# Optimization experiments

Measured on AMD Instinct MI355X. Metric: run time of the kernel, lower is better.

The kernel has to match this reference:

```python
"""Hybrid bidirectional encoder trunk: DEPTH pre-norm residual layers, each with a
Griffin-style gated parallel token-mixing sub-layer (four mixers on one shared
RMS-normalised input) followed by a squared-ReLU MLP, then a final RMSNorm.

Token mixers (each 4 heads, 256 of the 1024 mixing channels):
  A: global grouped-query attention, per-head RMS-normed q/k, 2-D axial rotary
     (row = t // GRID_W on the first half of each head, column = t % GRID_W on the
     second half), swept in 128-query blocks.
  B: 2-D neighbourhood attention over the token grid, min(8, ROWS) x 16 clamped
     window, keys/values gathered per 128-query row-block, learned per-head
     2-D relative-offset bias.
  C: windowed grouped-query attention (|t - s| <= 128) with ALiBi distance
     penalty and a learned per-head sink logit, in banded 128-blocks.
  D: multi-head latent attention (low-rank q and kv compression, decoupled
     shared rotary key), swept in 128-query blocks.
Input  x: (BATCH, SEQ, D_MODEL) float32.  Output: (BATCH, SEQ, D_MODEL).
"""
import jax, jax.numpy as jnp
from jax import lax
import numpy as np

D_MODEL = 1024
BATCH = 2
SEQ = 16384
DEPTH = 2

GRID_W = 64
HEAD_DIM = 64
QB = 128
N_BRANCH = 4
BRANCH_W = 256
A_HEADS = 4
A_KV_HEADS = 2
B_HEADS = 4
NA_ROWS = 8
NA_COLS = 16
C_HEADS = 4
C_KV_HEADS = 2
WINDOW = 128
D_HEADS = 4
MLA_Q_RANK = 192
MLA_KV_RANK = 128
MLA_NOPE = 64
MLA_ROPE = 32
MLA_V = 64
D_FF = 4 * D_MODEL
ROPE_THETA = 10000.0
EPS = 1e-6

IN_SPLITS = (
    A_HEADS * HEAD_DIM, A_KV_HEADS * HEAD_DIM, A_KV_HEADS * HEAD_DIM,
    B_HEADS * HEAD_DIM, B_HEADS * HEAD_DIM, B_HEADS * HEAD_DIM,
    C_HEADS * HEAD_DIM, C_KV_HEADS * HEAD_DIM, C_KV_HEADS * HEAD_DIM,
    MLA_Q_RANK, MLA_KV_RANK, MLA_ROPE,
)
IN_W = sum(IN_SPLITS)


def rms_norm(x, g):
    x32 = x.astype(jnp.float32)
    y = x32 * lax.rsqrt(jnp.mean(x32 * x32, axis=-1, keepdims=True) + EPS)
    return y.astype(x.dtype) * g


def rope(x, pos):
    """Rotate-half rotary on the last dim of x (B, S, ..., d) with positions pos (S,)."""
    d = x.shape[-1]
    half = d // 2
    inv = jnp.power(ROPE_THETA, -jnp.arange(half, dtype=jnp.float32) / half)
    ang = pos.astype(jnp.float32)[:, None] * inv
    ang = ang.reshape((ang.shape[0],) + (1,) * (x.ndim - 3) + (half,))
    c, s = jnp.cos(ang).astype(x.dtype), jnp.sin(ang).astype(x.dtype)
    x1, x2 = x[..., :half], x[..., half:]
    return jnp.concatenate([x1 * c - x2 * s, x2 * c + x1 * s], axis=-1)


def axial_rope(x, row, col):
    half = x.shape[-1] // 2
    return jnp.concatenate([rope(x[..., :half], row), rope(x[..., half:], col)], axis=-1)


def global_attention(q, k, v, scale):
    """q (B,S,Hk,G,dq), k (B,S,Hk,dq), v (B,S,Hk,dv) -> (B,S,Hk*G*dv), 128-query blocks."""
    B, S, Hk, G, dq = q.shape
    nb = S // QB
    qb = q.reshape(B, nb, QB, Hk, G, dq).transpose(1, 0, 2, 3, 4, 5)

    def one(qblk):
        s = jnp.einsum('bqkgd,bskd->bkgqs', qblk, k).astype(jnp.float32) * scale
        p = jax.nn.softmax(s, axis=-1).astype(v.dtype)
        return jnp.einsum('bkgqs,bskd->bqkgd', p, v)

    o = lax.map(one, qb)
    return o.transpose(1, 0, 2, 3, 4, 5).reshape(B, S, Hk * G * v.shape[-1])


def neighbourhood_attention(q, k, v, rel_bias):
    """q,k,v (B,S,H,hd); rel_bias (H, 2*NA_ROWS-1, 2*NA_COLS-1) -> (B,S,H*hd)."""
    B, S, H, hd = q.shape
    rows = S // GRID_W
    wr, wc = min(NA_ROWS, rows), NA_COLS
    nk = wr * wc
    t = jnp.arange(S, dtype=jnp.int32)
    r, c = t // GRID_W, t % GRID_W
    rs = jnp.clip(r - wr // 2, 0, rows - wr)
    cs = jnp.clip(c - wc // 2, 0, GRID_W - wc)
    kr = rs[:, None] + jnp.arange(wr, dtype=jnp.int32)
    kc = cs[:, None] + jnp.arange(wc, dtype=jnp.int32)
    idx = (kr[:, :, None] * GRID_W + kc[:, None, :]).reshape(S, nk)
    dr = kr - r[:, None] + (NA_ROWS - 1)
    dc = kc - c[:, None] + (NA_COLS - 1)
    bidx = (dr[:, :, None] * (2 * NA_COLS - 1) + dc[:, None, :]).reshape(S, nk)
    table = rel_bias.reshape(H, -1).astype(jnp.float32)
    nb = S // QB
    qb = q.reshape(B, nb, QB, H, hd).transpose(1, 0, 2, 3, 4)
    scale = hd ** -0.5

    def one(args):
        qblk, ib, bb = args
        kg, vg = k[:, ib], v[:, ib]
        s = jnp.einsum('bqhd,bqkhd->bhqk', qblk, kg).astype(jnp.float32) * scale
        s = s + table[:, bb][None]
        p = jax.nn.softmax(s, axis=-1).astype(v.dtype)
        return jnp.einsum('bhqk,bqkhd->bqhd', p, vg)

    o = lax.map(one, (qb, idx.reshape(nb, QB, nk), bidx.reshape(nb, QB, nk)))
    return o.transpose(1, 0, 2, 3, 4).reshape(B, S, H * hd)


def window_sink_attention(q, k, v, sink):
    """q (B,S,Hk,G,hd), k/v (B,S,Hk,hd), sink (Hk*G,) -> (B,S,Hk*G*hd)."""
    B, S, Hk, G, hd = q.shape
    nb = S // QB
    qb = q.reshape(B, nb, QB, Hk, G, hd)

    def bands(a):
        ap = jnp.pad(a, ((0, 0), (QB, QB), (0, 0), (0, 0))).reshape(B, nb + 2, QB, Hk, a.shape[-1])
        return jnp.concatenate([ap[:, :-2], ap[:, 1:-1], ap[:, 2:]], axis=2)

    kb, vb = bands(k), bands(v)
    s = jnp.einsum('bnqkgd,bnskd->bnkgqs', qb, kb).astype(jnp.float32) * (hd ** -0.5)
    i = jnp.arange(QB, dtype=jnp.int32)
    l = jnp.arange(3 * QB, dtype=jnp.int32)
    diff = i[:, None] - l[None, :] + QB
    kpos = (jnp.arange(nb, dtype=jnp.int32)[:, None] - 1) * QB + l[None, :]
    mask = (jnp.abs(diff) <= WINDOW)[None] & ((kpos >= 0) & (kpos < S))[:, None, :]
    slopes = jnp.exp2(-8.0 * jnp.arange(1, Hk * G + 1, dtype=jnp.float32) / (Hk * G))
    alibi = -slopes.reshape(Hk, G)[:, :, None, None] * jnp.abs(diff).astype(jnp.float32)
    s = jnp.where(mask[None, :, None, None], s + alibi, -jnp.inf)
    sk = jnp.broadcast_to(sink.reshape(Hk, G)[:, :, None, None].astype(jnp.float32), s.shape[:-1] + (1,))
    p = jax.nn.softmax(jnp.concatenate([s, sk], axis=-1), axis=-1)[..., :-1].astype(v.dtype)
    o = jnp.einsum('bnkgqs,bnskd->bnqkgd', p, vb)
    return o.reshape(B, S, Hk * G * hd)


def setup_inputs(seed: int = 0) -> dict:
    key = jax.random.key(seed)
    ks = jax.random.split(key, 24)

    def nrm(k, shape, scale):
        return jax.random.normal(k, shape, jnp.float32) * scale

    D = D_MODEL
    return {
        "x": nrm(ks[0], (BATCH, SEQ, D), 1.0),
        "norm1_g": 1.0 + nrm(ks[1], (DEPTH, D), 0.05),
        "w_in": nrm(ks[2], (DEPTH, D, IN_W), D ** -0.5),
        "w_gate": nrm(ks[3], (DEPTH, D, N_BRANCH * D), D ** -0.5),
        "b_gate": nrm(ks[4], (DEPTH, N_BRANCH * D), 0.1),
        "a_q_norm_g": 1.0 + nrm(ks[5], (DEPTH, HEAD_DIM), 0.05),
        "a_k_norm_g": 1.0 + nrm(ks[6], (DEPTH, HEAD_DIM), 0.05),
        "b_rel_bias": nrm(ks[7], (DEPTH, B_HEADS, 2 * NA_ROWS - 1, 2 * NA_COLS - 1), 0.5),
        "c_sink": nrm(ks[8], (DEPTH, C_HEADS), 0.5),
        "d_q_norm_g": 1.0 + nrm(ks[9], (DEPTH, MLA_Q_RANK), 0.05),
        "d_kv_norm_g": 1.0 + nrm(ks[10], (DEPTH, MLA_KV_RANK), 0.05),
        "d_w_uq": nrm(ks[11], (DEPTH, MLA_Q_RANK, D_HEADS * (MLA_NOPE + MLA_ROPE)), MLA_Q_RANK ** -0.5),
        "d_w_ukv": nrm(ks[12], (DEPTH, MLA_KV_RANK, D_HEADS * (MLA_NOPE + MLA_V)), MLA_KV_RANK ** -0.5),
        "w_branch": nrm(ks[13], (DEPTH, N_BRANCH, BRANCH_W, D), BRANCH_W ** -0.5),
        "w_o": nrm(ks[14], (DEPTH, D, D), D ** -0.5),
        "norm2_g": 1.0 + nrm(ks[15], (DEPTH, D), 0.05),
        "w_ff1": nrm(ks[16], (DEPTH, D, D_FF), D ** -0.5),
        "w_ff2": nrm(ks[17], (DEPTH, D_FF, D), D_FF ** -0.5),
        "final_g": 1.0 + nrm(ks[18], (D,), 0.05),
    }


def reference(x, norm1_g, w_in, w_gate, b_gate, a_q_norm_g, a_k_norm_g, b_rel_bias,
              c_sink, d_q_norm_g, d_kv_norm_g, d_w_uq, d_w_ukv, w_branch, w_o,
              norm2_g, w_ff1, w_ff2, final_g):
    B, S, D = x.shape
    t = jnp.arange(S, dtype=jnp.int32)
    row, col = t // GRID_W, t % GRID_W
    cuts = np.cumsum(IN_SPLITS)[:-1].tolist()
    for l in range(DEPTH):
        h = rms_norm(x, norm1_g[l])
        (aq, ak, av, bq, bk, bv, cq, ck, cv,
         c_q, c_kv, k_rope) = jnp.split(h @ w_in[l], cuts, axis=-1)

        aq = rms_norm(aq.reshape(B, S, A_HEADS, HEAD_DIM), a_q_norm_g[l])
        ak = rms_norm(ak.reshape(B, S, A_KV_HEADS, HEAD_DIM), a_k_norm_g[l])
        aq = axial_rope(aq.reshape(B, S, A_KV_HEADS, A_HEADS // A_KV_HEADS, HEAD_DIM), row, col)
        ak = axial_rope(ak, row, col)
        o_a = global_attention(aq, ak, av.reshape(B, S, A_KV_HEADS, HEAD_DIM), HEAD_DIM ** -0.5)

        o_b = neighbourhood_attention(bq.reshape(B, S, B_HEADS, HEAD_DIM),
                                      bk.reshape(B, S, B_HEADS, HEAD_DIM),
                                      bv.reshape(B, S, B_HEADS, HEAD_DIM), b_rel_bias[l])

        o_c = window_sink_attention(cq.reshape(B, S, C_KV_HEADS, C_HEADS // C_KV_HEADS, HEAD_DIM),
                                    ck.reshape(B, S, C_KV_HEADS, HEAD_DIM),
                                    cv.reshape(B, S, C_KV_HEADS, HEAD_DIM), c_sink[l])

        qd = (rms_norm(c_q, d_q_norm_g[l]) @ d_w_uq[l]).reshape(B, S, D_HEADS, MLA_NOPE + MLA_ROPE)
        q_nope, q_rot = qd[..., :MLA_NOPE], rope(qd[..., MLA_NOPE:], t)
        kvd = (rms_norm(c_kv, d_kv_norm_g[l]) @ d_w_ukv[l]).reshape(B, S, D_HEADS, MLA_NOPE + MLA_V)
        k_nope, vd = kvd[..., :MLA_NOPE], kvd[..., MLA_NOPE:]
        k_rot = jnp.broadcast_to(rope(k_rope[:, :, None, :], t), (B, S, D_HEADS, MLA_ROPE))
        qd = jnp.concatenate([q_nope, q_rot], axis=-1)[:, :, :, None, :]
        kd = jnp.concatenate([k_nope, k_rot], axis=-1)
        o_d = global_attention(qd, kd, vd, (MLA_NOPE + MLA_ROPE) ** -0.5)

        br = jnp.stack([o_a, o_b, o_c, o_d], axis=2)
        y = jnp.einsum('bsnc,ncd->bsnd', br, w_branch[l])
        g = jax.nn.sigmoid(h @ w_gate[l] + b_gate[l]).reshape(B, S, N_BRANCH, D)
        x = x + jnp.sum(g * y, axis=2) @ w_o[l]

        h2 = rms_norm(x, norm2_g[l])
        x = x + jnp.square(jax.nn.relu(h2 @ w_ff1[l])) @ w_ff2[l]
    return rms_norm(x, final_g)
```

## Files before the change

kernel.hip:

```cpp
#include <hip/hip_runtime.h>
#include <hip/hip_cooperative_groups.h>
#include <cstdio>
#include <cstdint>
namespace cg = cooperative_groups;

#ifndef PROBE_DUP
#define PROBE_DUP 0
#endif
#ifndef MK_PER_PHASE
#define MK_PER_PHASE 0
#endif

namespace pg8 {
#define PG8_LAS __attribute__((address_space(3)))
typedef unsigned short bf16_t;
typedef short bf16x8 __attribute__((ext_vector_type(8)));
typedef float f32x4 __attribute__((ext_vector_type(4)));
typedef float f32x2 __attribute__((ext_vector_type(2)));
typedef unsigned u32x4 __attribute__((ext_vector_type(4)));
typedef unsigned u32x2 __attribute__((ext_vector_type(2)));
constexpr int BM = 256, BK = 64, HALF = 128, HTB = HALF * BK * 2, STAGE_BYTES = 8 * HTB, NXCD = 8, WGM = 8;

__host__ __device__ __forceinline__ int lds_byte(int r, int c) { const int st = (r >> 4) * 2 + (c >> 5), rr = r & 15, cc = c & 31, ob = rr * 64 + cc * 2; return st * 1024 + (ob ^ (((ob >> 9) & 1) << 5)); }
__host__ __device__ __forceinline__ void stage_rc(int b, int& R, int& C) { const int st = b / 1024, sb = b % 1024, swz = sb ^ (((sb >> 9) & 1) << 5); R = (st >> 1) * 16 + swz / 64; C = (st & 1) * 32 + (swz % 64) / 2; }
// ... 33 lines not shown
                        for (int e = 0; e < 4; ++e) { float a = fmaxf(v0[e], 0.f), b = fmaxf(v1[e], 0.f); v0[e] = a * a; v1[e] = b * b; } }
                    u32x4 w; w.x = cvt_pk_bf16(v0[0], v0[1]); w.y = cvt_pk_bf16(v0[2], v0[3]); w.z = cvt_pk_bf16(v1[0], v1[1]); w.w = cvt_pk_bf16(v1[2], v1[3]);
                    *(u32x4*)(rowp + bj * HALF) = w; } }
    }
};
struct EpiMerge {
    static constexpr bool PERM = true;
    const bf16_t* Y; const float* bg; bf16_t* Z;
    __device__ __forceinline__ void operator()(const f32x4 (&acc)[2][2][4][2], const Unit& u, int wr, int wc, int fr, int fq) const {
        const int row0 = u.pm * BM + wr * 64 + fr, dcol = u.pn * 64 + 16 * wc + 4 * fq;
        f32x4 bv[2][2];
#pragma unroll
        for (int bj = 0; bj < 2; ++bj)
#pragma unroll
            for (int n = 0; n < 2; ++n) bv[bj][n] = *(const f32x4*)(bg + (2 * bj + n) * 1024 + dcol);
#pragma unroll
        for (int ai = 0; ai < 2; ++ai)
#pragma unroll
            for (int m = 0; m < 4; ++m) { const size_t r = (size_t)(row0 + ai * HALF + m * 16);
                const bf16_t* yp = Y + r * 4096 + dcol;
                f32x4 z = (f32x4){0.f, 0.f, 0.f, 0.f};
#pragma unroll
                for (int bj = 0; bj < 2; ++bj)
#pragma unroll
                    for (int n = 0; n < 2; ++n) { const u32x2 yw = *(const u32x2*)(yp + (2 * bj + n) * 1024);
                        const f32x4 y = (f32x4){bf_lo(yw.x), bf_hi(yw.x), bf_lo(yw.y), bf_hi(yw.y)};
                        const f32x4 a = acc[ai][bj][m][n] + bv[bj][n];
#pragma unroll
                        for (int e = 0; e < 4; ++e) z[e] += __builtin_amdgcn_rcpf(1.f + __builtin_amdgcn_exp2f(a[e] * -1.4426950408889634f)) * y[e]; }
                u32x2 w; w.x = cvt_pk_bf16(z[0], z[1]); w.y = cvt_pk_bf16(z[2], z[3]);
                *(u32x2*)(Z + r * 1024 + dcol) = w; }
    }
};
struct EpiRes {
    static constexpr bool PERM = false;
    const float* base; float* out; int ldc;
    __device__ __forceinline__ void operator()(const f32x4 (&acc)[2][2][4][2], const Unit& u, int wr, int wc, int fr, int fq) const {
        const int row0 = u.pm * BM + wr * 64 + fr, col0 = u.pn * BM + wc * 32 + 4 * fq;
#pragma unroll
        for (int ai = 0; ai < 2; ++ai)
#pragma unroll
            for (int m = 0; m < 4; ++m) { const size_t off = (size_t)(row0 + ai * HALF + m * 16) * ldc + col0;
#pragma unroll
                for (int bj = 0; bj < 2; ++bj)
#pragma unroll
                    for (int n = 0; n < 2; ++n) { const f32x4 b = *(const f32x4*)(base + off + bj * HALF + n * 16); *(f32x4*)(out + off + bj * HALF + n * 16) = b + acc[ai][bj][m][n]; } }
    }
};

template <class Epi, bool ALIGN_EPI>
__device__ __forceinline__ void gemm_phase(PG8_LAS unsigned char* lds, const Gemm g, const StaticOrder& S, const Epi& E) {
    int tid = threadIdx.x; asm volatile("" : "+v"(tid));
    const int wid = __builtin_amdgcn_readfirstlane(tid >> 6), lane = tid & 63, wr = wid >> 2, wc = wid & 3, fr = lane & 15, fq = lane >> 4;
    const int K = g.K, nt = K / BK;
    unsigned voffA[2], voffB[2];
#pragma unroll
    for (int i = 0; i < 2; ++i) { int R, C; stage_rc(tid * 16 + i * 8192, R, C); const int Rb = Epi::PERM ? ((R & ~31) + perm32(R & 31)) : R;
        voffA[i] = (unsigned)(R * g.lda + C) * 2u; voffB[i] = (unsigned)(Rb * g.ldb + C) * 2u; }
    const size_t kstep = (size_t)(BK * 2);
    const size_t hstepA = (size_t)HALF * g.lda * 2, hstepB = (size_t)HALF * g.ldb * 2;
    const size_t tstepA = 2 * hstepA, tstepB = 2 * hstepB;
    const unsigned ldsw = (unsigned)wid * 1024u;
    const int aoff = lds_byte(wr * 64 + fr, fq * 8), boff = lds_byte(wc * 32 + fr, fq * 8);
#define PG8_SA(b, h) (((b) * 2 + (h)) * HTB)
#define PG8_SB(b, h) ((4 + (b) * 2 + (h)) * HTB)
#define PG8_STAGE(bufoff, gbase, voff) do { _Pragma("unroll") for (int _i = 0; _i < 2; ++_i) \
        __builtin_amdgcn_global_load_lds((const unsigned*)((const char*)(gbase) + (voff)[_i]), (PG8_LAS unsigned*)(lds + (bufoff) + ldsw + _i * 8192), 16, 0, 0); } while (0)
#define PG8_LDA(dst, b, h) do { _Pragma("unroll") for (int m = 0; m < 4; ++m) _Pragma("unroll") for (int k = 0; k < 2; ++k) dst[m][k] = *(const PG8_LAS bf16x8*)(lds + PG8_SA(b, h) + aoff + m * 2048 + k * 1024); } while (0)
#define PG8_LDB(dst, b, h) do { _Pragma("unroll") for (int n = 0; n < 2; ++n) _Pragma("unroll") for (int k = 0; k < 2; ++k) dst[n][k] = *(const PG8_LAS bf16x8*)(lds + PG8_SB(b, h) + boff + n * 2048 + k * 1024); } while (0)
#define PG8_MMA(ai, bj, At, Bt) do { __builtin_amdgcn_s_setprio(1); _Pragma("unroll") for (int m = 0; m < 4; ++m) _Pragma("unroll") for (int n = 0; n < 2; ++n) _Pragma("unroll") for (int k = 0; k < 2; ++k) \
        acc[ai][bj][m][n] = __builtin_amdgcn_mfma_f32_16x16x32_bf16(Bt[n][k], At[m][k], acc[ai][bj][m][n], 0, 0, 0); __builtin_amdgcn_s_setprio(0); } while (0)
#define PG8_WAIT_V(n) asm volatile("s_waitcnt vmcnt(" #n ")" ::: "memory")
#define PG8_WAIT_L(n) asm volatile("s_waitcnt lgkmcnt(" #n ")" ::: "memory")
#define PG8_BAR __builtin_amdgcn_s_barrier()
#define PG8_SCHED __builtin_amdgcn_sched_barrier(0)
#define PG8_APTR(uu) ((const char*)g.A + (size_t)(uu).pm * tstepA + (size_t)((uu).pn >> g.a_shift) * (size_t)g.a_zoff * 2)
    Unit cur, nxt; int ui = 0;
    if (!S.next(0, cur)) return;
    f32x4 acc[2][2][4][2];
// ... 39 lines not shown
#pragma unroll
                for (int m = 0; m < 4; ++m)
#pragma unroll
                    for (int n = 0; n < 2; ++n) acc[a][b][m][n] = (f32x4){0.f, 0.f, 0.f, 0.f};
        cur = nxt; cA = nA; cB = nB; ++ui;
        if constexpr (ALIGN_EPI) { if (wr == 1) PG8_BAR; }
    }
    PG8_WAIT_V(0);
    if constexpr (!ALIGN_EPI) { if (wr == 0) PG8_BAR; }
    PG8_BAR;
#undef PG8_SA
#undef PG8_SB
#undef PG8_STAGE
#undef PG8_LDA
#undef PG8_LDB
#undef PG8_MMA
#undef PG8_WAIT_V
#undef PG8_WAIT_L
#undef PG8_BAR
#undef PG8_SCHED
#undef PG8_APTR
}
}

namespace att {
typedef unsigned short bf16_t;
typedef short bf16x8 __attribute__((ext_vector_type(8)));
typedef short s16x4 __attribute__((ext_vector_type(4)));
typedef float f32x16 __attribute__((ext_vector_type(16)));
typedef float f32x4 __attribute__((ext_vector_type(4)));
typedef unsigned u32x4 __attribute__((ext_vector_type(4)));
typedef unsigned u32x2 __attribute__((ext_vector_type(2)));
constexpr int SHM_V = 8192, SHM_K = 16384;
constexpr int OFF_V = 0, OFF_K = 2 * SHM_V, OFF_WS = OFF_K + 2 * SHM_K, OFF_TAB = OFF_WS + 2048, OFF_OST = OFF_TAB + 2048, LDS_BYTES = OFF_OST + 8 * 4096;
constexpr float LOG2E = 1.4426950408889634f;
constexpr float THR2 = 8.f * LOG2E;
#define SBAR() __builtin_amdgcn_sched_barrier(0)
__device__ __forceinline__ int crow(int r, int hi) { return (r & 3) + 8 * (r >> 2) + 4 * hi; }
__device__ __forceinline__ unsigned cvtpk(float lo, float hi) { unsigned r; asm volatile("v_cvt_pk_bf16_f32 %0, %1, %2" : "=v"(r) : "v"(lo), "v"(hi)); return r; }
__device__ __forceinline__ float bf_lo(unsigned w) { return __uint_as_float(w << 16); }
__device__ __forceinline__ float bf_hi(unsigned w) { return __uint_as_float(w & 0xffff0000u); }

struct UnitP {
    const bf16_t* Q; const bf16_t* K; const bf16_t* V; bf16_t* O;
    const bf16_t* K2;
    int ldq, ldk, ldv, ldo;
    int t_lo, nt;
    int q0;
    float cscale;
    float slope2, sink2;
    const float* cosT; const float* sinT;
};

template <int DQK> __device__ __forceinline__ int kaddr(int row, int chunk) {
    if (DQK == 64) return row * 128 + ((chunk ^ ((row >> 1) & 7)) << 4);
    else return row * 256 + ((chunk ^ (row & 15)) << 4);
}
__device__ __forceinline__ int v_st(int k, int c) { const int kk = (k & ~0xC) | ((k & 4) << 1) | ((k & 8) >> 1); return ((kk >> 3) * 2 + (c >> 5)) * 512 + ((kk & 7) * 32 + (c & 31)) * 2; }
__device__ __forceinline__ int v_rd_base(int lane) { return ((lane & 3) << 3) | (((lane >> 2) & 3) << 6) | (((lane >> 4) & 1) << 5) | (((lane >> 5) & 1) << 8); }
constexpr int v_rd_off(int d0, int ks, int half) { return d0 * 512 + ks * 2048 + half * 1024; }
template <int OFF> __device__ __forceinline__ s16x4 tr_read(int vb) { s16x4 r; asm volatile("ds_read_b64_tr_b16 %0, %1 offset:%2" : "=&v"(r) : "v"(vb), "i"(OFF) : "memory"); return r; }
template <int D0> __device__ __forceinline__ void pv_one(f32x16& od, int vb, bf16x8 pa0, bf16x8 pa1, bf16x8 pa2, bf16x8 pa3) {
    const s16x4 l0 = tr_read<v_rd_off(D0, 0, 0)>(vb), h0 = tr_read<v_rd_off(D0, 0, 1)>(vb), l1 = tr_read<v_rd_off(D0, 1, 0)>(vb), h1 = tr_read<v_rd_off(D0, 1, 1)>(vb);
    const s16x4 l2 = tr_read<v_rd_off(D0, 2, 0)>(vb), h2 = tr_read<v_rd_off(D0, 2, 1)>(vb), l3 = tr_read<v_rd_off(D0, 3, 0)>(vb), h3 = tr_read<v_rd_off(D0, 3, 1)>(vb);
    asm volatile("s_waitcnt lgkmcnt(0)" ::: "memory"); SBAR();
#define PK(L, H) (bf16x8){L[0], L[1], L[2], L[3], H[0], H[1], H[2], H[3]}
    od = __builtin_amdgcn_mfma_f32_32x32x16_bf16(pa0, PK(l0, h0), od, 0, 0, 0);
// ... 196 lines not shown
    SLOAD(SO, T0 + 1); if (2 < NT) SLOAD(SE, T0 + 2);
    SWAIT(); SWRITE(1, SO); __syncthreads();
    for (int j = 1; j + 1 < NT; j += 2) {
        SBAR(); QKT(pB0, pB1, K_lds + SHM_K, T0 + j);
        FSM(pA0, pA1, alA); SBAR();
        SLOAD(SO, T0 + j + 2); SBAR();
        PVT(vb0); PSM(pB0, pB1, alB);
        __syncthreads(); SWAIT(); SWRITE(0, SE);
        RESC2(alB); __syncthreads();
        SBAR(); QKT(pA0, pA1, K_lds, T0 + j + 1);
        FSM(pB0, pB1, alB); SBAR();
        if (j + 3 < NT) SLOAD(SE, T0 + j + 3); SBAR();
        PVT(vb0 + SHM_V); PSM(pA0, pA1, alA);
        __syncthreads(); SWAIT(); SWRITE(1, SO);
        RESC2(alA); __syncthreads();
    }
    SBAR(); QKT(pB0, pB1, K_lds + SHM_K, T0 + NT - 1);
    FSM(pA0, pA1, alA); SBAR();
    PVT(vb0); PSM(pB0, pB1, alB);
    __syncthreads(); RESC2(alB);
    FSM(pB0, pB1, alB); SBAR();
    PVT(vb0 + SHM_V);
    float rli[16];
    if (FAST) {
#pragma unroll
        for (int r = 0; r < 16; ++r) rli[r] = __builtin_amdgcn_rcpf(ol[r]);
    } else {
        if (MODE == 3) l_reg += __builtin_amdgcn_exp2f(P.sink2 - m_reg);
        if (hi == 0) li_l[r32] = l_reg; asm volatile("s_waitcnt lgkmcnt(0)" ::: "memory");
#pragma unroll
        for (int r = 0; r < 16; ++r) rli[r] = __builtin_amdgcn_rcpf(li_l[crow(r, hi)]);
    }
    bf16_t* Ow = P.O + (size_t)(wid * 32) * P.ldo;
    { char* stg = lds + OFF_OST + wid * 4096;
#pragma unroll
      for (int r = 0; r < 16; ++r) { const int orow = crow(r, hi);
#pragma unroll
        for (int d0 = 0; d0 < 2; ++d0) { const unsigned w = cvtpk(o[d0][r] * rli[r], 0.f); *(bf16_t*)(stg + (orow * 64 + d0 * 32 + r32) * 2) = (bf16_t)(w & 0xffffu); } }
      asm volatile("s_waitcnt lgkmcnt(0)" ::: "memory");
#pragma unroll
      for (int i = 0; i < 4; ++i) { const int row = i * 8 + (lane >> 3), ch = lane & 7; const u32x4 v = *(const u32x4*)(stg + row * 128 + ch * 16); *(u32x4*)(Ow + (size_t)row * P.ldo + ch * 8) = v; } }
#undef QKT
#undef PSM
#undef FSM
#undef PVT
#undef RESC2
    __syncthreads();
#undef SLOAD
#undef SWRITE
#undef SWAIT
#undef RESC
#undef FIX
}
#undef SBAR
}

typedef unsigned short bf16;
typedef float f32x4 __attribute__((ext_vector_type(4)));
typedef unsigned u32x4 __attribute__((ext_vector_type(4)));
typedef unsigned u32x2 __attribute__((ext_vector_type(2)));
#define LAS __attribute__((address_space(3)))

constexpr int T_TOK = 32768, SEQ = 16384, DM = 1024, FF = 4096, INW = 2144, INWP = 2304, DEPTH = 2;
constexpr float EPS = 1e-6f;
constexpr size_t MiB = 1u << 20;
constexpr size_t WS_COS = 1 * MiB, WS_SIN = 2 * MiB, WS_W = 4 * MiB, W_LAYER = 34 * MiB;
constexpr size_t WO_IN = 0, WO_G = WO_IN + (size_t)INWP * 1024 * 2, WO_D = WO_G + (size_t)4096 * 1024 * 2, WO_B = WO_D + (size_t)1024 * 384 * 2,
                 WO_O = WO_B + (size_t)4096 * 256 * 2, WO_1 = WO_O + (size_t)1024 * 1024 * 2, WO_2 = WO_1 + (size_t)4096 * 1024 * 2, WO_END = WO_2 + (size_t)4096 * 1024 * 2;
static_assert(WO_END <= W_LAYER, "weight map");
constexpr size_t WS_H = 72 * MiB, WS_BR = 136 * MiB, WS_BIG = 200 * MiB, WS_END = 456 * MiB;
constexpr size_t BIG_QKV = 0, BIG_DA = 144 * MiB, BIG_DX = 168 * MiB, BIG_KR = 232 * MiB;
constexpr int LDS_TOTAL = 147456;

#ifndef EN_MASK
// ... 142 lines not shown
        const double fs[13] = {1.0 / 1.5511210043330986e25, -1.0 / 2.5852016738884978e22, 1.0 / 5.109094217170944e19, -1.0 / 1.21645100408832e17, 1.0 / 3.55687428096e14,
                               -1.0 / 1.307674368e12, 1.0 / 6.2270208e9, -1.0 / 3.99168e7, 1.0 / 3.6288e5, -1.0 / 5.04e3, 1.0 / 1.2e2, -1.0 / 6.0, 1.0};
        const double fc[13] = {-1.0 / 6.204484017332394e23, 1.0 / 1.1240007277776077e21, -1.0 / 2.43290200817664e18, 1.0 / 6.402373705728e15, -1.0 / 2.0922789888e13,
                               1.0 / 8.71782912e10, -1.0 / 4.790016e8, 1.0 / 3.6288e6, -1.0 / 4.032e4, 1.0 / 7.2e2, -1.0 / 2.4e1, 1.0 / 2.0, -1.0};
#pragma unroll
        for (int q = 0; q < 13; ++q) { sp = __builtin_fma(sp, r2, fs[q]); cp = __builtin_fma(cp, r2, fc[q]); }
        cosT[idx] = (float)(-cp); sinT[idx] = (float)(sp * rr);
    }
}

__device__ __forceinline__ void phase_norm(const float* __restrict__ x, const float* __restrict__ g, bf16* __restrict__ out, int gw, int NGW, int lane) {
    asm volatile("" : "+v"(lane)); asm volatile("" : "+s"(gw));
    f32x4 gv[4];
#pragma unroll
    for (int j = 0; j < 4; ++j) gv[j] = ((const f32x4*)g)[lane + 64 * j];
    for (int m = gw; m < T_TOK; m += 2 * NGW) {
        const int m2 = m + NGW;
        const f32x4* xr = (const f32x4*)(x + (size_t)m * DM) + lane;
        const f32x4* xr2 = (const f32x4*)(x + (size_t)(m2 < T_TOK ? m2 : m) * DM) + lane;
        f32x4 v[4], w[4]; float s = 0.f, s2 = 0.f;
#pragma unroll
        for (int j = 0; j < 4; ++j) { v[j] = xr[64 * j]; w[j] = xr2[64 * j]; }
#pragma unroll
        for (int j = 0; j < 4; ++j) { s += (v[j].x * v[j].x + v[j].y * v[j].y) + (v[j].z * v[j].z + v[j].w * v[j].w); s2 += (w[j].x * w[j].x + w[j].y * w[j].y) + (w[j].z * w[j].z + w[j].w * w[j].w); }
        const float rstd = 1.0f / sqrtf(wave_sum(s) * (1.f / DM) + EPS), rstd2 = 1.0f / sqrtf(wave_sum(s2) * (1.f / DM) + EPS);
        u32x2* o8 = (u32x2*)(out + (size_t)m * DM) + lane;
#pragma unroll
        for (int j = 0; j < 4; ++j) { u32x2 q; q.x = pk2(v[j].x * rstd * gv[j].x, v[j].y * rstd * gv[j].y); q.y = pk2(v[j].z * rstd * gv[j].z, v[j].w * rstd * gv[j].w); o8[64 * j] = q; }
        if (m2 < T_TOK) { u32x2* o82 = (u32x2*)(out + (size_t)m2 * DM) + lane;
#pragma unroll
            for (int j = 0; j < 4; ++j) { u32x2 q; q.x = pk2(w[j].x * rstd2 * gv[j].x, w[j].y * rstd2 * gv[j].y); q.y = pk2(w[j].z * rstd2 * gv[j].z, w[j].w * rstd2 * gv[j].w); o82[64 * j] = q; } }
    }
}
__device__ __forceinline__ void phase_final_norm(float* x, const float* g, int gw, int NGW, int lane) {
    asm volatile("" : "+v"(lane)); asm volatile("" : "+s"(gw));
    f32x4 gv[4];
#pragma unroll
    for (int j = 0; j < 4; ++j) gv[j] = ((const f32x4*)g)[lane + 64 * j];
    for (int m = gw; m < T_TOK; m += NGW) {
        f32x4* xr = (f32x4*)(x + (size_t)m * DM) + lane;
        f32x4 v[4]; float s = 0.f;
#pragma unroll
        for (int j = 0; j < 4; ++j) { v[j] = xr[64 * j]; s += (v[j].x * v[j].x + v[j].y * v[j].y) + (v[j].z * v[j].z + v[j].w * v[j].w); }
        const float rstd = 1.0f / sqrtf(wave_sum(s) * (1.f / DM) + EPS);
#pragma unroll
        for (int j = 0; j < 4; ++j) xr[64 * j] = v[j] * rstd * gv[j];
    }
}

__device__ __forceinline__ void phase_prep(const Params& kp, LAS unsigned char* lds, int l, int gw, int NGW, int lane) {
    asm volatile("" : "+v"(lane)); asm volatile("" : "+s"(gw));
    unsigned char* const ws_ = PWS();
    bf16* QKV = (bf16*)(ws_ + WS_BIG + BIG_QKV); bf16* DA = (bf16*)(ws_ + WS_BIG + BIG_DA); bf16* KR = (bf16*)(ws_ + WS_BIG + BIG_KR);
    const float* cosT = (const float*)(ws_ + WS_COS); const float* sinT = (const float*)(ws_ + WS_SIN);
    const float* gq = PIN(5) + l * 64; const float* gk = PIN(6) + l * 64; const float* gdq = PIN(9) + l * 192; const float* gdkv = PIN(10) + l * 128;
    const int m16 = lane & 15;
    const f32x4 gq4 = *(const f32x4*)(gq + m16 * 4), gk4 = *(const f32x4*)(gk + m16 * 4);
    const f32x4 gdq4 = lane < 48 ? *(const f32x4*)(gdq + lane * 4) : (f32x4){0.f, 0.f, 0.f, 0.f};
    const f32x4 gdkv4 = lane < 32 ? *(const f32x4*)(gdkv + lane * 4) : (f32x4){0.f, 0.f, 0.f, 0.f};
    const float CA = 0.125f * 1.4426950408889634f;
    for (int t = gw; t < T_TOK; t += NGW) {
        bf16* row = QKV + (size_t)t * INWP;
        const int tin = t & (SEQ - 1), prow = tin >> 6, pcol = tin & 63;
        const int blk = m16 >> 3, i0 = (m16 & 7) * 4, ti = i0 & 15; const bool isx2 = i0 >= 16;
        const int posA = blk ? pcol : prow;
        const u32x2 wq = *(const u32x2*)(row + 4 * lane);
        const u32x2 wk = lane < 32 ? *(const u32x2*)(row + 256 + 4 * lane) : (u32x2){0u, 0u};
        const u32x2 wcq = lane < 48 ? *(const u32x2*)(row + 1792 + 4 * lane) : (u32x2){0u, 0u};
        const u32x2 wckv = lane < 32 ? *(const u32x2*)(row + 1984 + 4 * lane) : (u32x2){0u, 0u};
        const u32x2 wkr = lane < 8 ? *(const u32x2*)(row + 2112 + 4 * lane) : (u32x2){0u, 0u};
        const f32x4 cA = *(const f32x4*)(cosT + posA * 16 + ti), sA = *(const f32x4*)(sinT + posA * 16 + ti);
        const f32x4 cD = *(const f32x4*)(cosT + tin * 16 + ti), sD = *(const f32x4*)(sinT + tin * 16 + ti);
#pragma unroll
        for (int pass = 0; pass < 2; ++pass) {
            const bool act = (pass == 0) || (lane < 32);
            bf16* ptr = row + pass * 256 + 4 * lane;
            const u32x2 w = pass == 0 ? wq : wk;
            float x[4] = {bflo(w.x), bfhi(w.x), bflo(w.y), bfhi(w.y)};
            float ss = (x[0] * x[0] + x[1] * x[1]) + (x[2] * x[2] + x[3] * x[3]);
// ... 47 lines not shown
      const float bound2 = 8.f * gq * gk * L2E * 1.02f;
      nomaxA = __builtin_amdgcn_readfirstlane(bound2 <= 40.f ? 1 : 0) != 0; }
    if (AEN(0)) for (int u = u0; u < u1; ++u) { const int bh = u >> 6, qb = u & 63, b = bh >> 2, h = bh & 3; const size_t r0 = (size_t)b * SEQ;
        P.Q = QKV + (r0 + qb * 256) * INWP + h * 64; P.K = QKV + r0 * INWP + 256 + (h >> 1) * 64; P.V = QKV + r0 * INWP + 384 + (h >> 1) * 64; P.O = BR + (r0 + qb * 256) * 1024 + h * 64;
        P.ldq = INWP; P.ldk = INWP; P.ldv = INWP; P.ldo = 1024; P.t_lo = 0; P.nt = 256; P.q0 = qb * 256;
        if (nomaxA) att::attn_unit<0, true>(P, ldsg); else att::attn_unit<0, false>(P, ldsg); }
    if (AEN(1)) for (int u = u0; u < u1; ++u) { const int bh = u >> 6, qb = u & 63, b = bh >> 2, h = bh & 3; const size_t r0 = (size_t)b * SEQ;
        P.Q = DX + (r0 + qb * 256) * 1024 + h * 96; P.K = DX + r0 * 1024 + 384 + h * 128; P.V = DX + r0 * 1024 + 384 + h * 128 + 64; P.K2 = KR + r0 * 32; P.O = BR + (r0 + qb * 256) * 1024 + 768 + h * 64;
        P.ldq = 1024; P.ldk = 1024; P.ldv = 1024; P.ldo = 1024; P.t_lo = 0; P.nt = 256; P.q0 = qb * 256; P.cscale = 0.10206207261596575f * L2E;
        att::attn_unit<1>(P, ldsg); }
    if (AEN(3)) for (int u = u0; u < u1; ++u) { const int bh = u >> 6, qb = u & 63, b = bh >> 2, h = bh & 3; const size_t r0 = (size_t)b * SEQ;
        P.Q = QKV + (r0 + qb * 256) * INWP + 1280 + h * 64; P.K = QKV + r0 * INWP + 1536 + (h >> 1) * 64; P.V = QKV + r0 * INWP + 1664 + (h >> 1) * 64; P.O = BR + (r0 + qb * 256) * 1024 + 512 + h * 64;
        P.ldq = INWP; P.ldk = INWP; P.ldv = INWP; P.ldo = 1024; P.q0 = qb * 256;
        int lo = qb * 4 - 2, hi = qb * 4 + 6; lo = lo < 0 ? 0 : lo; hi = hi > 256 ? 256 : hi; P.t_lo = lo; P.nt = hi - lo;
        P.cscale = 0.125f * L2E; P.slope2 = __builtin_amdgcn_exp2f(-2.f * (float)(h + 1)) * L2E; P.sink2 = PIN(8)[l * 4 + h] * L2E;
        att::attn_unit<3>(P, ldsg); }
    if (AEN(2)) for (int u = u0; u < u1; ++u) { const int bh = u >> 6, qb = u & 63, b = bh >> 2, h = bh & 3; const size_t r0 = (size_t)b * SEQ;
        { float* tab = (float*)(ldsg + att::OFF_TAB); const float* src = PIN(7) + ((size_t)l * 4 + h) * 465;
          for (int i = threadIdx.x; i < 466; i += 512) tab[i] = i < 465 ? src[i] * L2E : -INFINITY;
          __syncthreads(); }
        P.Q = QKV + (r0 + qb * 256) * INWP + 512 + h * 64; P.K = QKV + r0 * INWP + 768 + h * 64; P.V = QKV + r0 * INWP + 1024 + h * 64; P.O = BR + (r0 + qb * 256) * 1024 + 256 + h * 64;
        P.ldq = INWP; P.ldk = INWP; P.ldv = INWP; P.ldo = 1024; P.q0 = qb * 256;
        const int ra = qb * 4, rb = qb * 4 + 3;
        int lo = ra - 4; lo = lo < 0 ? 0 : (lo > 248 ? 248 : lo);
        int hi = rb - 4; hi = hi < 0 ? 0 : (hi > 248 ? 248 : hi); hi += 8;
        if ((hi - lo) & 1) { if (hi < 256) ++hi; else --lo; }
        P.t_lo = lo; P.nt = hi - lo; P.cscale = 0.125f * L2E;
        att::attn_unit<2>(P, ldsg); }
}

template <int S_>
__device__ __forceinline__ void run_sub(const Params& kp, int l, LAS unsigned char* lds, unsigned char* lds_raw, int gw, int NGW, int lane, int vcu, int G, int bx) {
    constexpr int s = S_;
    unsigned char* ws = PWS(); float* xres = POUT();
    bf16* H = (bf16*)(ws + WS_H); bf16* BR = (bf16*)(ws + WS_BR); bf16* BIG = (bf16*)(ws + WS_BIG);
    unsigned char* wb = ws + WS_W + (size_t)l * W_LAYER;
    const float* xin = (l == 0) ? PIN(0) : xres;
    pg8::StaticOrder S;
    if constexpr (s == 0) { if (EN(1)) phase_norm(xin, PIN(1) + l * DM, H, gw, NGW, lane); }
    else if constexpr (s == 2) { if (EN(3)) phase_prep(kp, lds, l, gw, NGW, lane); }
    else if constexpr (s == 4) { if (EN(5)) { phase_attention(kp, lds, l, (char*)lds_raw, vcu, G); if (PROBE_DUP == 1 && l == 0) { __syncthreads(); phase_attention(kp, lds, l, (char*)lds_raw, vcu, G); } } }
    else if constexpr (s == 8) { if (EN(9)) phase_norm(xres, PIN(15) + l * DM, H, gw, NGW, lane); }
    else if constexpr (s == 1 || s == 3 || s == 5) {
        if (EN(2)) {
        pg8::Gemm g; pg8::EpiBf16<0> E;
        if (s == 1) { g = pg8::Gemm{H, (const bf16*)(wb + WO_IN), T_TOK, INWP, DM, DM, DM, 30, 0}; E = pg8::EpiBf16<0>{BIG + BIG_QKV / 2, INWP}; }
        else if (s == 3) { g = pg8::Gemm{BIG + BIG_DA / 2, (const bf16*)(wb + WO_D), T_TOK, 1024, 384, 384, 384, 30, 0}; E = pg8::EpiBf16<0>{BIG + BIG_DX / 2, 1024}; }
        else { g = pg8::Gemm{BR, (const bf16*)(wb + WO_B), T_TOK, 4096, 256, 1024, 256, 2, 256}; E = pg8::EpiBf16<0>{BIG, 4096}; }
        S.init(T_TOK, g.N, G, bx);
        pg8::gemm_phase<pg8::EpiBf16<0>, true>(lds, g, S, E); } }
    else if constexpr (s == 6) {
        if (EN(7)) {
        pg8::Gemm g{H, (const bf16*)(wb + WO_G), T_TOK, 4096, DM, DM, DM, 30, 0}; S.init(T_TOK, 4096, G, bx);
        pg8::EpiMerge E{BIG, PIN(4) + (size_t)l * 4096, BR};
        pg8::gemm_phase<pg8::EpiMerge, true>(lds, g, S, E); } }
    else if constexpr (s == 9) {
        if (EN(10)) {
        pg8::Gemm g{H, (const bf16*)(wb + WO_1), T_TOK, FF, DM, DM, DM, 30, 0}; S.init(T_TOK, FF, G, bx);
        pg8::EpiBf16<1> E{BIG, FF};
        pg8::gemm_phase<pg8::EpiBf16<1>, true>(lds, g, S, E);
        if (PROBE_DUP == 2 && l == 0) pg8::gemm_phase<pg8::EpiBf16<1>, true>(lds, g, S, E); } }
    else {
        if (EN(8)) {
        pg8::Gemm g; pg8::EpiRes E;
        if (s == 7) { g = pg8::Gemm{BR, (const bf16*)(wb + WO_O), T_TOK, DM, DM, DM, DM, 30, 0}; E = pg8::EpiRes{xin, xres, DM}; }
        else { g = pg8::Gemm{BIG, (const bf16*)(wb + WO_2), T_TOK, DM, FF, FF, FF, 30, 0}; E = pg8::EpiRes{xres, xres, DM}; }
        S.init(T_TOK, DM, G, bx);
        pg8::gemm_phase<pg8::EpiRes, true>(lds, g, S, E); } }
}

__global__ void __launch_bounds__(512, 2) fwd_megakernel(Params p) {
    extern __shared__ __attribute__((aligned(16))) unsigned char lds_raw[];
    cg::grid_group grid = cg::this_grid();
    LAS unsigned char* lds = (LAS unsigned char*)lds_raw;
    const int tid = threadIdx.x, lane = tid & 63, wave = __builtin_amdgcn_readfirstlane(tid >> 6);
    const int G = gridDim.x, bx = blockIdx.x;
    const int vcu = (G % 8 == 0) ? (bx % 8) * (G / 8) + bx / 8 : bx;
    const int gw = vcu * 8 + wave, NGW = G * 8;
    const int ph_lo = p.ph_lo, ph_hi = p.ph_hi;
    volatile LAS unsigned* MISC = (volatile LAS unsigned*)(lds + PAR_OFF);
    if (tid < 2) MISC[tid] = 0u;
    __syncthreads();
    const XcdBarrier xbar = xcd_barrier_post((unsigned*)p.ws, MISC);
#define RUN_PH(ph, ...) do { if (ph_lo <= (ph) && (ph) < ph_hi) { __VA_ARGS__; if ((ph) + 1 < ph_hi) { if ((ph) == 0) grid.sync(); else xcd_barrier(xbar); } } } while (0)
#define RUN_SUB(L, S_) RUN_PH(1 + (L) * 11 + (S_), run_sub<S_>(p, (L), lds, lds_raw, gw, NGW, lane, vcu, G, bx))
#define RUN_LAYER(L) do { RUN_SUB(L, 0); RUN_SUB(L, 1); RUN_SUB(L, 2); RUN_SUB(L, 3); RUN_SUB(L, 4); RUN_SUB(L, 5); RUN_SUB(L, 6); RUN_SUB(L, 7); RUN_SUB(L, 8); RUN_SUB(L, 9); RUN_SUB(L, 10); } while (0)
    RUN_PH(0, if (EN(0)) phase_prologue(p, lds, gw, NGW, wave, lane));
    RUN_LAYER(0);
    RUN_LAYER(1);
    RUN_PH(23, if (EN(12)) phase_final_norm(p.out, p.in[18], gw, NGW, lane));
}

extern "C" void kernel_launch(void* const* d_in, const int* in_sizes, int n_in, void* d_out, int out_size, void* d_ws, size_t ws_size, hipStream_t stream) {
    static int grid = 0;
    if (grid == 0) {
        if (n_in != 19 || in_sizes[0] != T_TOK * DM || out_size != T_TOK * DM || ws_size < WS_END) {
            fprintf(stderr, "kernel_launch: unexpected shapes (n_in %d, in0 %d, out %d, ws %zu); nothing launched\n", n_in, n_in > 0 ? in_sizes[0] : -1, out_size, ws_size); grid = -1; return; }
        int dev = 0, cus = 0, per_cu = 0;
        if (hipGetDevice(&dev) != hipSuccess || hipDeviceGetAttribute(&cus, hipDeviceAttributeMultiprocessorCount, dev) != hipSuccess) { grid = -1; return; }
        if (hipFuncSetAttribute((const void*)fwd_megakernel, hipFuncAttributeMaxDynamicSharedMemorySize, LDS_TOTAL) != hipSuccess) { fprintf(stderr, "kernel_launch: hipFuncSetAttribute failed\n"); grid = -1; return; }
        if (hipOccupancyMaxActiveBlocksPerMultiprocessor(&per_cu, (const void*)fwd_megakernel, 512, LDS_TOTAL) != hipSuccess || per_cu < 1) { fprintf(stderr, "kernel_launch: occupancy query failed (%d)\n", per_cu); per_cu = 1; }
        (void)hipGetLastError();
        grid = cus * per_cu;
    }
    if (grid < 0) return;
    if (hipMemsetAsync(d_ws, 0, 16384, stream) != hipSuccess) { fprintf(stderr, "kernel_launch: memset of the barrier words failed\n"); return; }
    Params prm{};
    for (int i = 0; i < 19; ++i) prm.in[i] = (const float*)d_in[i];
    prm.out = (float*)d_out; prm.ws = (unsigned char*)d_ws;
#if MK_PER_PHASE
    for (int ph = 0; ph < 24; ++ph) { prm.ph_lo = ph; prm.ph_hi = ph + 1; void* args[] = {&prm};
        hipError_t e = hipLaunchCooperativeKernel((const void*)fwd_megakernel, dim3(grid), dim3(512), args, LDS_TOTAL, stream);
        if (e != hipSuccess) { fprintf(stderr, "cooperative launch failed: %s (grid %d)\n", hipGetErrorString(e), grid); break; } }
#else
    prm.ph_lo = 0; prm.ph_hi = 24; void* args[] = {&prm};
    hipError_t e = hipLaunchCooperativeKernel((const void*)fwd_megakernel, dim3(grid), dim3(512), args, LDS_TOTAL, stream);
    if (e != hipSuccess) fprintf(stderr, "cooperative launch failed: %s (grid %d)\n", hipGetErrorString(e), grid);
#endif
}
```

Before: 6.106 ms.

## Store residual stream in bf16 and drop LDS staging in attention output

Result: faster. 5.973 ms (-2.2%).

```diff
diff --git a/kernel.hip b/kernel.hip
--- a/kernel.hip
+++ b/kernel.hip
@@ -89,19 +89,23 @@
                 *(u32x2*)(Z + r * 1024 + dcol) = w; }
     }
 };
-struct EpiRes {
-    static constexpr bool PERM = false;
-    const float* base; float* out; int ldc;
+template <bool BBF> struct EpiRes {
+    static constexpr bool PERM = true;
+    const void* base; bf16_t* out; int ldc;
     __device__ __forceinline__ void operator()(const f32x4 (&acc)[2][2][4][2], const Unit& u, int wr, int wc, int fr, int fq) const {
-        const int row0 = u.pm * BM + wr * 64 + fr, col0 = u.pn * BM + wc * 32 + 4 * fq;
+        const int row0 = u.pm * BM + wr * 64 + fr, col0 = u.pn * BM + wc * 32 + 8 * fq;
 #pragma unroll
         for (int ai = 0; ai < 2; ++ai)
 #pragma unroll
             for (int m = 0; m < 4; ++m) { const size_t off = (size_t)(row0 + ai * HALF + m * 16) * ldc + col0;
 #pragma unroll
-                for (int bj = 0; bj < 2; ++bj)
-#pragma unroll
-                    for (int n = 0; n < 2; ++n) { const f32x4 b = *(const f32x4*)(base + off + bj * HALF + n * 16); *(f32x4*)(out + off + bj * HALF + n * 16) = b + acc[ai][bj][m][n]; } }
+                for (int bj = 0; bj < 2; ++bj) { f32x4 b0, b1;
+                    if (BBF) { const u32x4 w = *(const u32x4*)((const bf16_t*)base + off + bj * HALF);
+                        b0 = (f32x4){bf_lo(w.x), bf_hi(w.x), bf_lo(w.y), bf_hi(w.y)}; b1 = (f32x4){bf_lo(w.z), bf_hi(w.z), bf_lo(w.w), bf_hi(w.w)}; }
+                    else { const float* bp = (const float*)base + off + bj * HALF; b0 = *(const f32x4*)bp; b1 = *(const f32x4*)(bp + 4); }
+                    const f32x4 v0 = b0 + acc[ai][bj][m][0], v1 = b1 + acc[ai][bj][m][1];
+                    u32x4 w; w.x = cvt_pk_bf16(v0[0], v0[1]); w.y = cvt_pk_bf16(v0[2], v0[3]); w.z = cvt_pk_bf16(v1[0], v1[1]); w.w = cvt_pk_bf16(v1[2], v1[3]);
+                    *(u32x4*)(out + off + bj * HALF) = w; } }
     }
 };
 
@@ -207,7 +211,7 @@
 typedef unsigned u32x4 __attribute__((ext_vector_type(4)));
 typedef unsigned u32x2 __attribute__((ext_vector_type(2)));
 constexpr int SHM_V = 8192, SHM_K = 16384;
-constexpr int OFF_V = 0, OFF_K = 2 * SHM_V, OFF_WS = OFF_K + 2 * SHM_K, OFF_TAB = OFF_WS + 2048, OFF_OST = OFF_TAB + 2048, LDS_BYTES = OFF_OST + 8 * 4096;
+constexpr int OFF_V = 0, OFF_K = 2 * SHM_V, OFF_WS = OFF_K + 2 * SHM_K, OFF_TAB = OFF_WS + 2048, LDS_BYTES = OFF_TAB + 2048;
 constexpr float LOG2E = 1.4426950408889634f;
 constexpr float THR2 = 8.f * LOG2E;
 #define SBAR() __builtin_amdgcn_sched_barrier(0)
@@ -470,14 +474,10 @@
         for (int r = 0; r < 16; ++r) rli[r] = __builtin_amdgcn_rcpf(li_l[crow(r, hi)]);
     }
     bf16_t* Ow = P.O + (size_t)(wid * 32) * P.ldo;
-    { char* stg = lds + OFF_OST + wid * 4096;
-#pragma unroll
-      for (int r = 0; r < 16; ++r) { const int orow = crow(r, hi);
-#pragma unroll
-        for (int d0 = 0; d0 < 2; ++d0) { const unsigned w = cvtpk(o[d0][r] * rli[r], 0.f); *(bf16_t*)(stg + (orow * 64 + d0 * 32 + r32) * 2) = (bf16_t)(w & 0xffffu); } }
-      asm volatile("s_waitcnt lgkmcnt(0)" ::: "memory");
-#pragma unroll
-      for (int i = 0; i < 4; ++i) { const int row = i * 8 + (lane >> 3), ch = lane & 7; const u32x4 v = *(const u32x4*)(stg + row * 128 + ch * 16); *(u32x4*)(Ow + (size_t)row * P.ldo + ch * 8) = v; } }
+#pragma unroll
+    for (int r = 0; r < 16; ++r) { const int orow = crow(r, hi);
+#pragma unroll
+        for (int d0 = 0; d0 < 2; ++d0) { const unsigned w = cvtpk(o[d0][r] * rli[r], 0.f); Ow[(size_t)orow * P.ldo + d0 * 32 + r32] = (bf16_t)(w & 0xffffu); } }
 #undef QKT
 #undef PSM
 #undef FSM
@@ -686,19 +686,54 @@
             for (int j = 0; j < 4; ++j) { u32x2 q; q.x = pk2(w[j].x * rstd2 * gv[j].x, w[j].y * rstd2 * gv[j].y); q.y = pk2(w[j].z * rstd2 * gv[j].z, w[j].w * rstd2 * gv[j].w); o82[64 * j] = q; } }
     }
 }
-__device__ __forceinline__ void phase_final_norm(float* x, const float* g, int gw, int NGW, int lane) {
+__device__ __forceinline__ void phase_norm_bf(const bf16* __restrict__ x, const float* __restrict__ g, bf16* __restrict__ out, int gw, int NGW, int lane) {
     asm volatile("" : "+v"(lane)); asm volatile("" : "+s"(gw));
-    f32x4 gv[4];
-#pragma unroll
-    for (int j = 0; j < 4; ++j) gv[j] = ((const f32x4*)g)[lane + 64 * j];
-    for (int m = gw; m < T_TOK; m += NGW) {
-        f32x4* xr = (f32x4*)(x + (size_t)m * DM) + lane;
-        f32x4 v[4]; float s = 0.f;
-#pragma unroll
-        for (int j = 0; j < 4; ++j) { v[j] = xr[64 * j]; s += (v[j].x * v[j].x + v[j].y * v[j].y) + (v[j].z * v[j].z + v[j].w * v[j].w); }
-        const float rstd = 1.0f / sqrtf(wave_sum(s) * (1.f / DM) + EPS);
-#pragma unroll
-        for (int j = 0; j < 4; ++j) xr[64 * j] = v[j] * rstd * gv[j];
+    f32x4 gv[2][2];
+#pragma unroll
+    for (int j = 0; j < 2; ++j) { gv[j][0] = *(const f32x4*)(g + 8 * lane + 512 * j); gv[j][1] = *(const f32x4*)(g + 8 * lane + 512 * j + 4); }
+    for (int m = gw; m < T_TOK; m += 2 * NGW) {
+        const int m2 = (m + NGW) < T_TOK ? (m + NGW) : m;
+        u32x4 a[2], b[2];
+#pragma unroll
+        for (int j = 0; j < 2; ++j) { a[j] = *(const u32x4*)(x + (size_t)m * DM + 8 * lane + 512 * j); b[j] = *(const u32x4*)(x + (size_t)m2 * DM + 8 * lane + 512 * j); }
+        float s1 = 0.f, s2 = 0.f;
+#pragma unroll
+        for (int j = 0; j < 2; ++j)
+#pragma unroll
+            for (int e = 0; e < 4; ++e) { const float p = bflo(a[j][e]), q = bfhi(a[j][e]), r = bflo(b[j][e]), t = bfhi(b[j][e]); s1 += p * p + q * q; s2 += r * r + t * t; }
+        const float rs1 = 1.0f / sqrtf(wave_sum(s1) * (1.f / DM) + EPS), rs2 = 1.0f / sqrtf(wave_sum(s2) * (1.f / DM) + EPS);
+#pragma unroll
+        for (int j = 0; j < 2; ++j) { u32x4 w1, w2;
+#pragma unroll
+            for (int e = 0; e < 4; ++e) { const float g0 = gv[j][e >> 1][(e & 1) * 2], g1 = gv[j][e >> 1][(e & 1) * 2 + 1];
+                w1[e] = pk2(bflo(a[j][e]) * rs1 * g0, bfhi(a[j][e]) * rs1 * g1); w2[e] = pk2(bflo(b[j][e]) * rs2 * g0, bfhi(b[j][e]) * rs2 * g1); }
+            *(u32x4*)(out + (size_t)m * DM + 8 * lane + 512 * j) = w1;
+            if (m2 != m) *(u32x4*)(out + (size_t)m2 * DM + 8 * lane + 512 * j) = w2; }
+    }
+}
+__device__ __forceinline__ void phase_final_norm(const bf16* __restrict__ x, const float* __restrict__ g, float* __restrict__ out, int gw, int NGW, int lane) {
+    asm volatile("" : "+v"(lane)); asm volatile("" : "+s"(gw));
+    f32x4 gv[2][2];
+#pragma unroll
+    for (int j = 0; j < 2; ++j) { gv[j][0] = *(const f32x4*)(g + 8 * lane + 512 * j); gv[j][1] = *(const f32x4*)(g + 8 * lane + 512 * j + 4); }
+    for (int m = gw; m < T_TOK; m += 2 * NGW) {
+        const int m2 = (m + NGW) < T_TOK ? (m + NGW) : m;
+        u32x4 a[2], b[2];
+#pragma unroll
+        for (int j = 0; j < 2; ++j) { a[j] = *(const u32x4*)(x + (size_t)m * DM + 8 * lane + 512 * j); b[j] = *(const u32x4*)(x + (size_t)m2 * DM + 8 * lane + 512 * j); }
+        float s1 = 0.f, s2 = 0.f;
+#pragma unroll
+        for (int j = 0; j < 2; ++j)
+#pragma unroll
+            for (int e = 0; e < 4; ++e) { const float p = bflo(a[j][e]), q = bfhi(a[j][e]), r = bflo(b[j][e]), t = bfhi(b[j][e]); s1 += p * p + q * q; s2 += r * r + t * t; }
+        const float rs1 = 1.0f / sqrtf(wave_sum(s1) * (1.f / DM) + EPS), rs2 = 1.0f / sqrtf(wave_sum(s2) * (1.f / DM) + EPS);
+#pragma unroll
+        for (int j = 0; j < 2; ++j) {
+            float* o1 = out + (size_t)m * DM + 8 * lane + 512 * j; float* o2 = out + (size_t)m2 * DM + 8 * lane + 512 * j;
+            const f32x4 x0 = (f32x4){bflo(a[j][0]), bfhi(a[j][0]), bflo(a[j][1]), bfhi(a[j][1])}, x1 = (f32x4){bflo(a[j][2]), bfhi(a[j][2]), bflo(a[j][3]), bfhi(a[j][3])};
+            const f32x4 y0 = (f32x4){bflo(b[j][0]), bfhi(b[j][0]), bflo(b[j][1]), bfhi(b[j][1])}, y1 = (f32x4){bflo(b[j][2]), bfhi(b[j][2]), bflo(b[j][3]), bfhi(b[j][3])};
+            *(f32x4*)o1 = x0 * rs1 * gv[j][0]; *(f32x4*)(o1 + 4) = x1 * rs1 * gv[j][1];
+            if (m2 != m) { *(f32x4*)o2 = y0 * rs2 * gv[j][0]; *(f32x4*)(o2 + 4) = y1 * rs2 * gv[j][1]; } }
     }
 }
 
@@ -812,15 +847,16 @@
 template <int S_>
 __device__ __forceinline__ void run_sub(const Params& kp, int l, LAS unsigned char* lds, unsigned char* lds_raw, int gw, int NGW, int lane, int vcu, int G, int bx) {
     constexpr int s = S_;
-    unsigned char* ws = PWS(); float* xres = POUT();
-    bf16* H = (bf16*)(ws + WS_H); bf16* BR = (bf16*)(ws + WS_BR); bf16* BIG = (bf16*)(ws + WS_BIG);
+    unsigned char* ws = PWS();
+    bf16* H = (bf16*)POUT();
+    bf16* XR = (bf16*)(ws + WS_H);
+    bf16* BR = (bf16*)(ws + WS_BR); bf16* BIG = (bf16*)(ws + WS_BIG);
     unsigned char* wb = ws + WS_W + (size_t)l * W_LAYER;
-    const float* xin = (l == 0) ? PIN(0) : xres;
     pg8::StaticOrder S;
-    if constexpr (s == 0) { if (EN(1)) phase_norm(xin, PIN(1) + l * DM, H, gw, NGW, lane); }
+    if constexpr (s == 0) { if (EN(1)) { if (l == 0) phase_norm(PIN(0), PIN(1), H, gw, NGW, lane); else phase_norm_bf(XR, PIN(1) + l * DM, H, gw, NGW, lane); } }
     else if constexpr (s == 2) { if (EN(3)) phase_prep(kp, lds, l, gw, NGW, lane); }
     else if constexpr (s == 4) { if (EN(5)) { phase_attention(kp, lds, l, (char*)lds_raw, vcu, G); if (PROBE_DUP == 1 && l == 0) { __syncthreads(); phase_attention(kp, lds, l, (char*)lds_raw, vcu, G); } } }
-    else if constexpr (s == 8) { if (EN(9)) phase_norm(xres, PIN(15) + l * DM, H, gw, NGW, lane); }
+    else if constexpr (s == 8) { if (EN(9)) phase_norm_bf(XR, PIN(15) + l * DM, H, gw, NGW, lane); }
     else if constexpr (s == 1 || s == 3 || s == 5) {
         if (EN(2)) {
         pg8::Gemm g; pg8::EpiBf16<0> E;
@@ -842,11 +878,12 @@
         if (PROBE_DUP == 2 && l == 0) pg8::gemm_phase<pg8::EpiBf16<1>, true>(lds, g, S, E); } }
     else {
         if (EN(8)) {
-        pg8::Gemm g; pg8::EpiRes E;
-        if (s == 7) { g = pg8::Gemm{BR, (const bf16*)(wb + WO_O), T_TOK, DM, DM, DM, DM, 30, 0}; E = pg8::EpiRes{xin, xres, DM}; }
-        else { g = pg8::Gemm{BIG, (const bf16*)(wb + WO_2), T_TOK, DM, FF, FF, FF, 30, 0}; E = pg8::EpiRes{xres, xres, DM}; }
+        pg8::Gemm g;
+        if (s == 7) g = pg8::Gemm{BR, (const bf16*)(wb + WO_O), T_TOK, DM, DM, DM, DM, 30, 0};
+        else g = pg8::Gemm{BIG, (const bf16*)(wb + WO_2), T_TOK, DM, FF, FF, FF, 30, 0};
         S.init(T_TOK, DM, G, bx);
-        pg8::gemm_phase<pg8::EpiRes, true>(lds, g, S, E); } }
+        if (s == 7 && l == 0) { pg8::EpiRes<false> E{PIN(0), XR, DM}; pg8::gemm_phase<pg8::EpiRes<false>, true>(lds, g, S, E); }
+        else { pg8::EpiRes<true> E{XR, XR, DM}; pg8::gemm_phase<pg8::EpiRes<true>, true>(lds, g, S, E); } } }
 }
 
 __global__ void __launch_bounds__(512, 2) fwd_megakernel(Params p) {
@@ -868,7 +905,7 @@
     RUN_PH(0, if (EN(0)) phase_prologue(p, lds, gw, NGW, wave, lane));
     RUN_LAYER(0);
     RUN_LAYER(1);
-    RUN_PH(23, if (EN(12)) phase_final_norm(p.out, p.in[18], gw, NGW, lane));
+    RUN_PH(23, if (EN(12)) phase_final_norm((const bf16*)(p.ws + WS_H), p.in[18], p.out, gw, NGW, lane));
 }
 
 extern "C" void kernel_launch(void* const* d_in, const int* in_sizes, int n_in, void* d_out, int out_size, void* d_ws, size_t ws_size, hipStream_t stream) {
```
